# Performance work log

Measured on AMD Instinct MI355X. Metric: run time of the kernel, lower is better.

The kernel has to match this reference:

```python
import jax, jax.numpy as jnp
from jax import lax

D_MODEL = 2048
BATCH = 8
SEQ = 2048
DEPTH = 2
DEC_BATCH = 128
DEC_SEQ = 4
PAST_LEN = 8192

N_A_LAYERS = DEPTH // 2
N_B_LAYERS = DEPTH - N_A_LAYERS
N_META = 16
A_HEADS = 4
A_DV = D_MODEL // A_HEADS
A_DK = A_DV // 2
A_CHUNK = 128
A_GATE_CAP = 15.0
A_IN_COLS = 2 * A_HEADS * A_DK + 2 * A_HEADS * A_DV + 2 * A_HEADS
B_HEADS = 32
B_DH = D_MODEL // B_HEADS
B_KV_HEADS = 4
B_GROUP = B_HEADS // B_KV_HEADS
WINDOW = 128
B_BLOCK = 128
D_FF = ((8 * D_MODEL // 3 + 255) // 256) * 256
EPS = 1e-6


def rms_norm(x, g):
    xf = x.astype(jnp.float32)
    y = xf * lax.rsqrt(jnp.mean(xf * xf, axis=-1, keepdims=True) + EPS)
    return (y * g.astype(jnp.float32)).astype(x.dtype)


def swiglu_ffn(x, w_in, w_out):
    g, u = jnp.split(x @ w_in, 2, axis=-1)
    return (jax.nn.silu(g) * u) @ w_out


def alibi_slopes():
    h = jnp.arange(1, B_HEADS + 1, dtype=jnp.float32)
    return jnp.exp2(-8.0 * h / B_HEADS).reshape(B_KV_HEADS, B_GROUP)


def mlstm_project(xn, w_in, b_gate):
    bsz, t = xn.shape[0], xn.shape[1]
    p = xn @ w_in
    qk = A_HEADS * A_DK
    hv = A_HEADS * A_DV
    cuts = [qk, 2 * qk, 2 * qk + hv, 2 * qk + 2 * hv, 2 * qk + 2 * hv + A_HEADS]
    q, k, v, o, ig, fg = jnp.split(p, cuts, axis=-1)
    q = q.reshape(bsz, t, A_HEADS, A_DK)
    k = k.reshape(bsz, t, A_HEADS, A_DK) * (A_DK ** -0.5)
    v = v.reshape(bsz, t, A_HEADS, A_DV)
    gates = jnp.concatenate([ig, fg], axis=-1).astype(jnp.float32) + b_gate.astype(jnp.float32)
    gates = A_GATE_CAP * jnp.tanh(gates / A_GATE_CAP)
    ig, fg = jnp.split(gates, 2, axis=-1)
    return q, k, v, o, ig, jax.nn.log_sigmoid(fg)


def mlstm_chunk(carry, inp):
    c_prev, n_prev, m_prev = carry
    q, k, v, ig, log_f = inp
    q = q.astype(jnp.float32)
    k = k.astype(jnp.float32)
    v = v.astype(jnp.float32)
    L = q.shape[1]
    b = jnp.cumsum(log_f, axis=1).transpose(0, 2, 1)
    igt = ig.transpose(0, 2, 1)
    causal = jnp.tril(jnp.ones((L, L), dtype=bool))
    d_log = jnp.where(causal, b[..., :, None] - b[..., None, :] + igt[..., None, :], -jnp.inf)
    inter_log = b + m_prev[..., None]
    m_t = jnp.maximum(inter_log, jnp.max(d_log, axis=-1))
    w_intra = jnp.exp(d_log - m_t[..., None])
    w_inter = jnp.exp(inter_log - m_t)
    s = jnp.einsum('blhd,bshd->bhls', q, k) * w_intra
    num = jnp.einsum('bhls,bshv->bhlv', s, v) + w_inter[..., None] * jnp.einsum('blhd,bhdv->bhlv', q, c_prev)
    den = jnp.sum(s, axis=-1) + w_inter * jnp.einsum('blhd,bhd->bhl', q, n_prev)
    den = jnp.maximum(jnp.abs(den), jnp.exp(-m_t))
    h = (num / den[..., None]).transpose(0, 2, 1, 3)
    b_last = b[..., -1]
    w_log = b_last[..., None] - b + igt
    m_new = jnp.maximum(b_last + m_prev, jnp.max(w_log, axis=-1))
    w_state = jnp.exp(w_log - m_new[..., None])
    decay = jnp.exp(b_last + m_prev - m_new)
    c_new = decay[..., None, None] * c_prev + jnp.einsum('bhs,bshd,bshv->bhdv', w_state, k, v)
    n_new = decay[..., None] * n_prev + jnp.einsum('bhs,bshd->bhd', w_state, k)
    return (c_new, n_new, m_new), h


def mlstm_prompt(q, k, v, ig, log_f):
    bsz = q.shape[0]
    zero = (jnp.zeros((bsz, A_HEADS, A_DK, A_DV), jnp.float32),
            jnp.zeros((bsz, A_HEADS, A_DK), jnp.float32),
            jnp.zeros((bsz, A_HEADS), jnp.float32))
    arrs = (q, k, v, ig, log_f)
    carry, h_meta = mlstm_chunk(zero, tuple(a[:, :N_META] for a in arrs))

    def to_chunks(a):
        r = a[:, N_META:]
        nc = r.shape[1] // A_CHUNK
        return jnp.moveaxis(r.reshape((bsz, nc, A_CHUNK) + r.shape[2:]), 1, 0)

    carry, h_seq = lax.scan(mlstm_chunk, carry, tuple(to_chunks(a) for a in arrs))
    h_seq = jnp.moveaxis(h_seq, 0, 1).reshape(bsz, -1, A_HEADS, A_DV)
    return jnp.concatenate([h_meta, h_seq], axis=1), carry


def mlstm_out(h, o, head_gain, w_out, dtype):
    hn = h * lax.rsqrt(jnp.mean(h * h, axis=-1, keepdims=True) + EPS)
    hn = hn.reshape(h.shape[0], h.shape[1], A_HEADS * A_DV) * head_gain.astype(jnp.float32)
    return (hn * jax.nn.sigmoid(o.astype(jnp.float32))).astype(dtype) @ w_out


def shared_kv(h, kv_norm, w_kv, k_norm):
    xn = rms_norm(h, kv_norm)
    kv = (xn @ w_kv).reshape(h.shape[0], h.shape[1], 2, B_KV_HEADS, B_DH)
    return rms_norm(kv[:, :, 0], k_norm), kv[:, :, 1]


def b_queries(xn, w_q, q_norm):
    q = (xn @ w_q).reshape(xn.shape[0], xn.shape[1], B_KV_HEADS, B_GROUP, B_DH)
    return rms_norm(q, q_norm)


def sink_attention(q, k, v, valid, dist, sinks):
    slopes = alibi_slopes()
    s = jnp.einsum('bnqgrd,bnkgd->bngrqk', q, k).astype(jnp.float32) * (B_DH ** -0.5)
    s = s - slopes[None, None, :, :, None, None] * dist[None, :, None, None]
    s = jnp.where(valid[None, :, None, None], s, -jnp.inf)
    sink = sinks.astype(jnp.float32)[None, None, :, :, None]
    mx = jnp.maximum(jnp.max(s, axis=-1), sink)
    p = jnp.exp(s - mx[..., None])
    den = jnp.sum(p, axis=-1) + jnp.exp(sink - mx)
    return jnp.einsum('bngrqk,bnkgd->bnqgrd', p / den[..., None], v.astype(jnp.float32))


def window_attn_prompt(q, k, v, sinks):
    bsz, t = q.shape[0], q.shape[1]
    nb = -(-t // B_BLOCK)
    pad = nb * B_BLOCK - t
    qb = jnp.pad(q, ((0, 0), (0, pad), (0, 0), (0, 0), (0, 0))).reshape(bsz, nb, B_BLOCK, B_KV_HEADS, B_GROUP, B_DH)
    kp = jnp.pad(k, ((0, 0), (B_BLOCK, pad), (0, 0), (0, 0))).reshape(bsz, nb + 1, B_BLOCK, B_KV_HEADS, B_DH)
    vp = jnp.pad(v, ((0, 0), (B_BLOCK, pad), (0, 0), (0, 0))).reshape(bsz, nb + 1, B_BLOCK, B_KV_HEADS, B_DH)
    meta_shape = (bsz, nb, N_META, B_KV_HEADS, B_DH)
    keys = jnp.concatenate([jnp.broadcast_to(k[:, None, :N_META], meta_shape), kp[:, :-1], kp[:, 1:]], axis=2)
    vals = jnp.concatenate([jnp.broadcast_to(v[:, None, :N_META], meta_shape), vp[:, :-1], vp[:, 1:]], axis=2)
    blk = jnp.arange(nb)[:, None]
    t_pos = blk * B_BLOCK + jnp.arange(B_BLOCK)[None, :]
    s_band = (blk - 1) * B_BLOCK + jnp.arange(2 * B_BLOCK)[None, :]
    s_meta = jnp.broadcast_to(jnp.arange(N_META)[None, :], (nb, N_META))
    s_all = jnp.concatenate([s_meta, s_band], axis=1)
    is_meta = jnp.concatenate([jnp.ones((N_META,), bool), jnp.zeros((2 * B_BLOCK,), bool)])
    rel = t_pos[:, :, None] - s_all[:, None, :]
    band_ok = (rel >= 0) & (rel < WINDOW) & (s_all[:, None, :] >= 0) & (s_all[:, None, :] < t)
    valid = jnp.where(is_meta[None, None, :], rel >= WINDOW, band_ok)
    dist = jnp.minimum(rel, WINDOW).astype(jnp.float32)
    o = sink_attention(qb, keys, vals, valid, dist, sinks)
    return o.reshape(bsz, nb * B_BLOCK, B_HEADS * B_DH)[:, :t]


def window_attn_sample(q, k_new, v_new, k_meta, v_meta, k_win, v_win, sinks):
    bsz, s_len = q.shape[0], q.shape[1]
    keys = jnp.concatenate([k_meta, k_win, k_new.astype(k_win.dtype)], axis=1)[:, None]
    vals = jnp.concatenate([v_meta, v_win, v_new.astype(v_win.dtype)], axis=1)[:, None]
    t_pos = PAST_LEN + jnp.arange(s_len)
    s_all = jnp.concatenate([jnp.arange(N_META), PAST_LEN - WINDOW + jnp.arange(WINDOW), PAST_LEN + jnp.arange(s_len)])
    is_meta = jnp.concatenate([jnp.ones((N_META,), bool), jnp.zeros((WINDOW + s_len,), bool)])
    rel = t_pos[:, None] - s_all[None, :]
    valid = jnp.where(is_meta[None, :], rel >= WINDOW, (rel >= 0) & (rel < WINDOW))
    dist = jnp.minimum(rel, WINDOW).astype(jnp.float32)
    o = sink_attention(q[:, None], keys, vals, valid[None], dist[None], sinks)
    return o.reshape(bsz, s_len, B_HEADS * B_DH)


def trunk(h, a_mixer, make_kv, b_mixer, ffn_norm, w_ffn_in, w_ffn_out, mix_norm):
    a_states = []
    kv = None
    for layer in range(DEPTH):
        if layer == N_A_LAYERS:
            kv = make_kv(h)
        h = h + 0.5 * swiglu_ffn(rms_norm(h, ffn_norm[layer, 0]), w_ffn_in[layer, 0], w_ffn_out[layer, 0])
        xn = rms_norm(h, mix_norm[layer])
        if layer < N_A_LAYERS:
            out, st = a_mixer(layer, xn)
            a_states.append(st)
        else:
            out = b_mixer(layer - N_A_LAYERS, xn, kv)
        h = h + out
        h = h + 0.5 * swiglu_ffn(rms_norm(h, ffn_norm[layer, 1]), w_ffn_in[layer, 1], w_ffn_out[layer, 1])
    return h, a_states, kv


def setup_inputs(seed: int = 0) -> dict:
    key = jax.random.key(seed)
    ks = jax.random.split(key, 32)

    def nrm(k, shape, scale):
        return jax.random.normal(k, shape, jnp.float32) * scale

    f_bias = jnp.linspace(3.0, 6.0, A_HEADS, dtype=jnp.float32)[None, :] + nrm(ks[20], (N_A_LAYERS, A_HEADS), 0.1)
    i_bias = nrm(ks[21], (N_A_LAYERS, A_HEADS), 0.1)
    return {
        'x_prompt': nrm(ks[0], (BATCH, SEQ, D_MODEL), 1.0),
        'x_sample': nrm(ks[1], (DEC_BATCH, DEC_SEQ, D_MODEL), 1.0),
        'state_C': nrm(ks[2], (N_A_LAYERS, DEC_BATCH, A_HEADS, A_DK, A_DV), 0.1),
        'state_n': nrm(ks[3], (N_A_LAYERS, DEC_BATCH, A_HEADS, A_DK), 0.1),
        'state_m': nrm(ks[4], (N_A_LAYERS, DEC_BATCH, A_HEADS), 1.0),
        'cache_k_meta': nrm(ks[5], (DEC_BATCH, N_META, B_KV_HEADS, B_DH), 1.0),
        'cache_v_meta': nrm(ks[6], (DEC_BATCH, N_META, B_KV_HEADS, B_DH), 1.0),
        'cache_k_win': nrm(ks[7], (DEC_BATCH, WINDOW, B_KV_HEADS, B_DH), 1.0),
        'cache_v_win': nrm(ks[8], (DEC_BATCH, WINDOW, B_KV_HEADS, B_DH), 1.0),
        'meta_tokens': nrm(ks[9], (N_META, D_MODEL), 1.0),
        'ffn_norm': 1.0 + nrm(ks[10], (DEPTH, 2, D_MODEL), 0.02),
        'w_ffn_in': nrm(ks[11], (DEPTH, 2, D_MODEL, 2 * D_FF), D_MODEL ** -0.5),
        'w_ffn_out': nrm(ks[12], (DEPTH, 2, D_FF, D_MODEL), D_FF ** -0.5),
        'mix_norm': 1.0 + nrm(ks[13], (DEPTH, D_MODEL), 0.02),
        'w_a_in': nrm(ks[14], (N_A_LAYERS, D_MODEL, A_IN_COLS), D_MODEL ** -0.5),
        'b_a_gate': jnp.concatenate([i_bias, f_bias], axis=-1),
        'a_head_norm': 1.0 + nrm(ks[15], (N_A_LAYERS, A_HEADS * A_DV), 0.02),
        'w_a_out': nrm(ks[16], (N_A_LAYERS, A_HEADS * A_DV, D_MODEL), (A_HEADS * A_DV) ** -0.5),
        'kv_norm': 1.0 + nrm(ks[17], (D_MODEL,), 0.02),
        'w_kv': nrm(ks[18], (D_MODEL, 2 * B_KV_HEADS * B_DH), D_MODEL ** -0.5),
        'k_norm': 1.0 + nrm(ks[19], (B_DH,), 0.02),
        'w_q': nrm(ks[22], (N_B_LAYERS, D_MODEL, B_HEADS * B_DH), D_MODEL ** -0.5),
        'q_norm': 1.0 + nrm(ks[23], (N_B_LAYERS, B_DH), 0.02),
        'sinks': nrm(ks[24], (N_B_LAYERS, B_HEADS), 0.5),
# ... rest of the reference not shown
```

## Files before the change

kernel.hip:

```cpp
#include <hip/hip_runtime.h>
#include <cstdio>
#include <cstdint>
namespace pg8 {
#define PG8_LAS __attribute__((address_space(3)))
typedef unsigned short bf16_t;
typedef short bf16x8 __attribute__((ext_vector_type(8)));
typedef float f32x4 __attribute__((ext_vector_type(4)));
typedef unsigned u32x4 __attribute__((ext_vector_type(4)));
constexpr int BM = 256, BK = 64, HALF = 128, HTB = HALF * BK * 2  , STAGE_BYTES = 8 * HTB, NXCD = 8, WGM = 8;

__host__ __device__ __forceinline__ int lds_byte(int r, int c) { const int st = (r >> 4) * 2 + (c >> 5), rr = r & 15, cc = c & 31, ob = rr * 64 + cc * 2; return st * 1024 + (ob ^ (((ob >> 9) & 1) << 5)); }
__host__ __device__ __forceinline__ void stage_rc(int b, int& R, int& C) { const int st = b / 1024, sb = b % 1024, swz = sb ^ (((sb >> 9) & 1) << 5); R = (st >> 1) * 16 + swz / 64; C = (st & 1) * 32 + (swz % 64) / 2; }
__host__ __device__ __forceinline__ int perm32(int rho) { const int n = rho >> 4, i = rho & 15; return 8 * (i >> 2) + 4 * n + (i & 3); }

struct Unit { int pm, pn; };
struct Gemm { const bf16_t* A; const bf16_t* Bt; int M, N, K; };

struct StaticOrder {
    int nM, nN, nwg, G, c;
    __host__ __device__ void init(int M, int N, int G_, int c_) { nM = M / BM; nN = N / BM; nwg = nM * nN; G = G_; c = c_; }
    __host__ __device__ bool next(int i, Unit& u) const {
        const long L = (long)i * G + c; if (L >= nwg) return false;
        int wgid = (int)L; { const int q = nwg / NXCD, r = nwg % NXCD, xcd = wgid % NXCD, off = wgid / NXCD; wgid = (xcd < r ? xcd * (q + 1) : r * (q + 1) + (xcd - r) * q) + off; }
        const int nig = WGM * nN, gid = wgid / nig, fm = gid * WGM, gsz = (nM - fm) < WGM ? (nM - fm) : WGM;
// ... 229 lines not shown
    if (threadIdx.x == 0) {
        unsigned* bar = b.bar;
        __builtin_amdgcn_s_waitcnt(0);
        unsigned nloc = b.st[0], nx = b.st[1];
        if (nloc == 0u) { xcd_barrier_complete(bar, b.x, nloc, nx); b.st[0] = nloc; b.st[1] = nx; }
        const unsigned old = xb_add(&bar[XB_XSUB(b.x)], 1u);
        const unsigned gen = old / nloc;
        if (old + 1u == (gen + 1u) * nloc) {
            __builtin_amdgcn_fence(__ATOMIC_RELEASE, "agent");
            asm volatile("s_waitcnt vmcnt(0)" ::: "memory");
            const unsigned og = xb_add(&bar[XB_TOP], 1u);
            const unsigned tg = og / nx;
            if (og + 1u == (tg + 1u) * nx) xb_add(&bar[XB_TOPGEN], 1u);
            else XB_SPIN(xb_ld(&bar[XB_TOPGEN]) == tg, bar);
            __builtin_amdgcn_fence(__ATOMIC_ACQUIRE, "agent");
            xb_add(&bar[XB_XGEN(b.x)], 1u);
            asm volatile("s_waitcnt vmcnt(0)" ::: "memory");
        } else {
            XB_SPIN(xb_ld(&bar[XB_XGEN(b.x)]) == gen, bar);
            __builtin_amdgcn_fence(__ATOMIC_ACQUIRE, "agent");
            asm volatile("s_waitcnt vmcnt(0)" ::: "memory");
        }
    }
    __syncthreads();
}

__device__ __forceinline__ float row_rscale(const float* ssq, int row, int fq) {
    const f32x4* p = (const f32x4*)(ssq + (size_t)row * 32 + 8 * fq);
    const f32x4 a = p[0], b = p[1];
    float s = ((a.x + a.y) + (a.z + a.w)) + ((b.x + b.y) + (b.z + b.w));
    s += __shfl_xor(s, 16); s += __shfl_xor(s, 32);
    return rsqrtf(s * (1.0f / DM) + EPS);
}
__device__ __forceinline__ float silu_f(float g) { return g * __builtin_amdgcn_rcpf(1.0f + __expf(-g)); }

struct EpiSwiglu {
    static constexpr bool PERM = true, AFTER_DRAIN = false;
    bf16* O; const float* ssq;
    __device__ __forceinline__ void operator()(const f32x4 (&acc)[2][2][4][2], const pg8::Unit& u, int wr, int wc, int fr, int fq) const {
        const int row0 = u.pm * 256 + wr * 64 + fr, col0 = u.pn * 128 + wc * 32 + 8 * fq;
#pragma unroll
        for (int ai = 0; ai < 2; ++ai)
#pragma unroll
            for (int m = 0; m < 4; ++m) {
                const int row = row0 + ai * 128 + m * 16;
                const float r = row_rscale(ssq, row, fq);
                float o[8];
#pragma unroll
                for (int n = 0; n < 2; ++n)
#pragma unroll
                    for (int j = 0; j < 4; ++j) o[4 * n + j] = silu_f(acc[ai][0][m][n][j] * r) * (acc[ai][1][m][n][j] * r);
                v4u w; w.x = pk2(o[0], o[1]); w.y = pk2(o[2], o[3]); w.z = pk2(o[4], o[5]); w.w = pk2(o[6], o[7]);
                *(v4u*)(O + (size_t)row * DFF + col0) = w;
            }
    }
};
template <bool FINAL> struct EpiResid {
    static constexpr bool PERM = true, AFTER_DRAIN = false;
    float* H; bf16* AB; float* ssq; float sc; float* out;
    __device__ __forceinline__ void operator()(const f32x4 (&acc)[2][2][4][2], const pg8::Unit& u, int wr, int wc, int fr, int fq) const {
        const int row0 = u.pm * 256 + wr * 64 + fr, col0 = u.pn * 256 + wc * 32 + 8 * fq;
#pragma unroll
        for (int ai = 0; ai < 2; ++ai)
#pragma unroll
            for (int m = 0; m < 4; ++m) {
                const int row = row0 + ai * 128 + m * 16;
                const float* hp = H + (size_t)row * DM + col0;
                float ss = 0.f;
                float* op = nullptr;
                if (FINAL) {
                    if (row < MPR) { const int b = row / TP, t = row - b * TP; if (t >= NMETA) op = out + O_YP + ((size_t)b * SEQ + (t - NMETA)) * DM + col0; }
                    else if (row < MREAL) op = out + O_YS + (size_t)(row - MPR) * DM + col0;
                }
#pragma unroll
                for (int bj = 0; bj < 2; ++bj) {
                    const f32x4 h0 = *(const f32x4*)(hp + bj * 128), h1 = *(const f32x4*)(hp + bj * 128 + 4);
                    const f32x4 n0 = h0 + acc[ai][bj][m][0] * sc, n1 = h1 + acc[ai][bj][m][1] * sc;
                    if (FINAL) { if (op) { *(f32x4*)(op + bj * 128) = n0; *(f32x4*)(op + bj * 128 + 4) = n1; } }
                    else {
                        *(f32x4*)(H + (size_t)row * DM + col0 + bj * 128) = n0; *(f32x4*)(H + (size_t)row * DM + col0 + bj * 128 + 4) = n1;
                        v4u w; w.x = pk2(n0[0], n0[1]); w.y = pk2(n0[2], n0[3]); w.z = pk2(n1[0], n1[1]); w.w = pk2(n1[2], n1[3]);
                        *(v4u*)(AB + (size_t)row * DM + col0 + bj * 128) = w;
                        ss += (n0[0] * n0[0] + n0[1] * n0[1]) + (n0[2] * n0[2] + n0[3] * n0[3]) + (n1[0] * n1[0] + n1[1] * n1[1]) + (n1[2] * n1[2] + n1[3] * n1[3]);
                    }
                }
                if (!FINAL) { ss += __shfl_xor(ss, 16); ss += __shfl_xor(ss, 32); if (fq == 0) ssq[(size_t)row * 32 + u.pn * 4 + wc] = ss; }
            }
    }
};
struct EpiQkvo {
    static constexpr bool PERM = true, AFTER_DRAIN = false;
    bf16* O; const float* ssq; float* gates; const float* bias;
    __device__ __forceinline__ void operator()(const f32x4 (&acc)[2][2][4][2], const pg8::Unit& u, int wr, int wc, int fr, int fq) const {
        const int row0 = u.pm * 256 + wr * 64 + fr, col0 = u.pn * 256 + wc * 32 + 8 * fq;
        const bool gate_tile = (u.pn == NAIN / 256);
        f32x4 bi = (f32x4){0.f, 0.f, 0.f, 0.f}, bf = bi;
        if (gate_tile) { bi = *(const f32x4*)bias; bf = *(const f32x4*)(bias + 4); }
#pragma unroll
        for (int ai = 0; ai < 2; ++ai)
#pragma unroll
            for (int m = 0; m < 4; ++m) {
                const int row = row0 + ai * 128 + m * 16;
                const float r = row_rscale(ssq, row, fq);
                if (!gate_tile) {
#pragma unroll
                    for (int bj = 0; bj < 2; ++bj) { const f32x4 v0 = acc[ai][bj][m][0] * r, v1 = acc[ai][bj][m][1] * r;
                        v4u w; w.x = pk2(v0[0], v0[1]); w.y = pk2(v0[2], v0[3]); w.z = pk2(v1[0], v1[1]); w.w = pk2(v1[2], v1[3]);
                        *(v4u*)(O + (size_t)row * NAIN + col0 + bj * 128) = w; }
                } else if (wc == 0 && fq == 0) {
                    const f32x4 xi = acc[ai][0][m][0] * r + bi, xf = acc[ai][0][m][1] * r + bf;
                    f32x4 gi, gf;
#pragma unroll
                    for (int j = 0; j < 4; ++j) { gi[j] = 15.0f * tanhf(xi[j] * (1.0f / 15.0f)); const float c = 15.0f * tanhf(xf[j] * (1.0f / 15.0f));
                        gf[j] = fminf(c, 0.f) - log1pf(expf(-fabsf(c))); }
                    *(f32x4*)(gates + (size_t)row * 8) = gi; *(f32x4*)(gates + (size_t)row * 8 + 4) = gf;
                }
            }
    }
};
struct EpiHead {
    static constexpr bool PERM = true, AFTER_DRAIN = false;
    bf16* O0; int ld0; bf16* O1; int ld1; int norm_tiles; const float* ssq; const float* gain; float post;
    __device__ __forceinline__ void operator()(const f32x4 (&acc)[2][2][4][2], const pg8::Unit& u, int wr, int wc, int fr, int fq) const {
        const int row0 = u.pm * 256 + wr * 64 + fr;
        const bool normed = u.pn < norm_tiles;
        bf16* base = normed ? O0 + (size_t)u.pn * 256 : O1 + (size_t)(u.pn - norm_tiles) * 256;
        const int ld = normed ? ld0 : ld1;
        f32x4 gn[2][2];
#pragma unroll
        for (int bj = 0; bj < 2; ++bj)
#pragma unroll
            for (int n = 0; n < 2; ++n) gn[bj][n] = normed ? *(const f32x4*)(gain + 32 * bj + 8 * fq + 4 * n) * post : (f32x4){1.f, 1.f, 1.f, 1.f};
#pragma unroll
        for (int ai = 0; ai < 2; ++ai)
#pragma unroll
            for (int m = 0; m < 4; ++m) {
                const int row = row0 + ai * 128 + m * 16;
                const float r = row_rscale(ssq, row, fq);
                f32x4 x[2][2]; float ms = 0.f;
#pragma unroll
                for (int bj = 0; bj < 2; ++bj)
#pragma unroll
                    for (int n = 0; n < 2; ++n) { x[bj][n] = acc[ai][bj][m][n] * r; const f32x4 q = x[bj][n] * x[bj][n]; ms += (q[0] + q[1]) + (q[2] + q[3]); }
                ms += __shfl_xor(ms, 16); ms += __shfl_xor(ms, 32);
                const float inv = normed ? rsqrtf(ms * (1.0f / 64.0f) + EPS) : 1.0f;
#pragma unroll
                for (int bj = 0; bj < 2; ++bj) { const f32x4 v0 = x[bj][0] * inv * gn[bj][0], v1 = x[bj][1] * inv * gn[bj][1];
                    v4u w; w.x = pk2(v0[0], v0[1]); w.y = pk2(v0[2], v0[3]); w.z = pk2(v1[0], v1[1]); w.w = pk2(v1[2], v1[3]);
                    *(v4u*)(base + (size_t)row * ld + wc * 64 + 32 * bj + 8 * fq) = w; }
            }
    }
};

__device__ __forceinline__ void cvt_item(const float* W, int ldw, int col0, int nvalid, int K, const float* gain, float scale, bf16* dst, int drow0, int k0, LAS float* scr, int lane) {
    const int nl = lane & 31, kh = lane >> 5;
#pragma unroll 8
    for (int i = 0; i < 32; ++i) { const int kk = 2 * i + kh; float v = 0.f;
        if (nl < nvalid) { v = W[(size_t)(k0 + kk) * ldw + col0 + nl] * scale; if (gain) v *= gain[k0 + kk]; }
        scr[kk * 33 + nl] = v; }
    LDS_WAIT(); asm volatile("" ::: "memory");
    const int c = lane & 7;
#pragma unroll
    for (int j = 0; j < 4; ++j) { const int n = (lane >> 3) + 8 * j; const LAS float* s = scr + (8 * c) * 33 + n;
        v4u o; o.x = pk2(s[0 * 33], s[1 * 33]); o.y = pk2(s[2 * 33], s[3 * 33]); o.z = pk2(s[4 * 33], s[5 * 33]); o.w = pk2(s[6 * 33], s[7 * 33]);
        *(v4u*)(dst + (size_t)(drow0 + n) * K + k0 + 8 * c) = o; }
    LDS_WAIT(); asm volatile("" ::: "memory");
}
struct Args { const float* in[25]; float* out; unsigned char* ws; };
enum { I_XP = 0, I_XS, I_SC, I_SN, I_SM, I_CKM, I_CVM, I_CKW, I_CVW, I_META, I_FFNN, I_WFI, I_WFO, I_MIXN, I_WAI, I_BAG, I_AHN, I_WAO, I_KVN, I_WKV, I_KN, I_WQ, I_QN, I_SINK, I_WBO };

__device__ __forceinline__ void p0_prologue(const Args& a, LAS unsigned char* lds, int gw, int NGW, int wave, int lane) {
    LAS float* scr = (LAS float*)(lds + wave * 16384);
    unsigned char* ws = a.ws;
    constexpr int IT_W1 = (DM / 64) * (2 * DFF / 32), IT_W2 = (DFF / 64) * (DM / 32), IT_AIN = (DM / 64) * (NAIN_PAD / 32), IT_SQ = (DM / 64) * (DM / 32), IT_KV = (DM / 64) * (512 / 32);
    constexpr int NITEMS = 4 * IT_W1 + 4 * IT_W2 + IT_AIN + IT_SQ + IT_KV + IT_SQ + IT_SQ;
    for (int it = gw; it < NITEMS; it += NGW) {
        int r = it;
        if (r < 4 * IT_W1) {
            const int f = r / IT_W1; r -= f * IT_W1; const int nblk = 2 * DFF / 32, kb = r / nblk, nb = r % nblk, n0 = 32 * nb, tile = n0 >> 8, within = n0 & 255;
            const int col0 = within < 128 ? 128 * tile + within : DFF + 128 * tile + (within - 128);
            cvt_item(a.in[I_WFI] + (size_t)f * DM * 2 * DFF, 2 * DFF, col0, 32, DM, a.in[I_FFNN] + f * DM, 1.0f, (bf16*)(ws + WS_W1 + f * SZ_W1), n0, 64 * kb, scr, lane); continue; }
        r -= 4 * IT_W1;
        if (r < 4 * IT_W2) {
            const int f = r / IT_W2; r -= f * IT_W2; const int nblk = DM / 32, kb = r / nblk, nb = r % nblk;
            cvt_item(a.in[I_WFO] + (size_t)f * DFF * DM, DM, 32 * nb, 32, DFF, nullptr, 1.0f, (bf16*)(ws + WS_W2 + f * SZ_W2), 32 * nb, 64 * kb, scr, lane); continue; }
        r -= 4 * IT_W2;
        if (r < IT_AIN) {
            const int nblk = NAIN_PAD / 32, kb = r / nblk, nb = r % nblk, n0 = 32 * nb;
            const int nvalid = n0 < NAIN ? 32 : (n0 == NAIN ? 8 : 0); const float sc = (n0 >= 1024 && n0 < 2048) ? 0.0625f : 1.0f;
            cvt_item(a.in[I_WAI], NAIN + 8, n0 < NAIN ? n0 : NAIN, nvalid, DM, a.in[I_MIXN], sc, (bf16*)(ws + WS_WAIN), n0, 64 * kb, scr, lane); continue; }
        r -= IT_AIN;
        if (r < IT_SQ) { const int nblk = DM / 32, kb = r / nblk, nb = r % nblk;
            cvt_item(a.in[I_WAO], DM, 32 * nb, 32, DM, nullptr, 1.0f, (bf16*)(ws + WS_WAOUT), 32 * nb, 64 * kb, scr, lane); continue; }
        r -= IT_SQ;
        if (r < IT_KV) { const int nblk = 512 / 32, kb = r / nblk, nb = r % nblk, n0 = 32 * nb, tile = n0 >> 8, within = n0 & 255, bj = within >> 7, wc = (within >> 5) & 3;
            cvt_item(a.in[I_WKV], 512, 256 * tile + 64 * wc + 32 * bj, 32, DM, a.in[I_KVN], 1.0f, (bf16*)(ws + WS_WKV), n0, 64 * kb, scr, lane); continue; }
        r -= IT_KV;
        if (r < IT_SQ) { const int nblk = DM / 32, kb = r / nblk, nb = r % nblk, n0 = 32 * nb, tile = n0 >> 8, within = n0 & 255, bj = within >> 7, wc = (within >> 5) & 3;
            cvt_item(a.in[I_WQ], DM, 256 * tile + 64 * wc + 32 * bj, 32, DM, a.in[I_MIXN] + DM, 1.0f, (bf16*)(ws + WS_WQ), n0, 64 * kb, scr, lane); continue; }
        r -= IT_SQ;
        { const int nblk = DM / 32, kb = r / nblk, nb = r % nblk;
          cvt_item(a.in[I_WBO], DM, 32 * nb, 32, DM, nullptr, 1.0f, (bf16*)(ws + WS_WBO), 32 * nb, 64 * kb, scr, lane); }
    }
    float* H = (float*)(ws + WS_H); bf16* AB = (bf16*)(ws + WS_AB); float* SSQ = (float*)(ws + WS_SSQ);
    for (int row = gw; row < MP; row += NGW) {
        const float* src = nullptr;
        if (row < MPR) { const int b = row / TP, t = row - b * TP; src = t < NMETA ? a.in[I_META] + (size_t)t * DM : a.in[I_XP] + ((size_t)b * SEQ + (t - NMETA)) * DM; }
        else if (row < MREAL) src = a.in[I_XS] + (size_t)(row - MPR) * DM;
        float ss = 0.f;
#pragma unroll
        for (int j = 0; j < 4; ++j) {
            f32x4 v0 = (f32x4){0.f, 0.f, 0.f, 0.f}, v1 = v0;
            if (src) { v0 = *(const f32x4*)(src + 512 * j + 8 * lane); v1 = *(const f32x4*)(src + 512 * j + 8 * lane + 4); }
            *(f32x4*)(H + (size_t)row * DM + 512 * j + 8 * lane) = v0; *(f32x4*)(H + (size_t)row * DM + 512 * j + 8 * lane + 4) = v1;
            v4u w; w.x = pk2(v0[0], v0[1]); w.y = pk2(v0[2], v0[3]); w.z = pk2(v1[0], v1[1]); w.w = pk2(v1[2], v1[3]);
            *(v4u*)(AB + (size_t)row * DM + 512 * j + 8 * lane) = w;
            ss += (v0[0] * v0[0] + v0[1] * v0[1]) + (v0[2] * v0[2] + v0[3] * v0[3]) + (v1[0] * v1[0] + v1[1] * v1[1]) + (v1[2] * v1[2] + v1[3] * v1[3]);
        }
        ss = wave_sum(ss);
        if (lane < 32) SSQ[(size_t)row * 32 + lane] = lane == 0 ? ss : 0.f;
    }
}

constexpr int ML_KN = 0, ML_KNS = 272, ML_KT = 34816, ML_KTS = 272, ML_VT = 69632, ML_VTS = 272, ML_CTB = ML_VT + 80 * 272  , ML_CTBS = 528, ML_GA = ML_CTB + 80 * 528  ;
static_assert(ML_GA + 2816 <= SCR_BYTES, "mLSTM LDS map");

#define ML_HALF(DH) do { \
    _Pragma("unroll") for (int jb = 0; jb < 8; ++jb) _Pragma("unroll") for (int ks = 0; ks < 4; ++ks) { \
        const bf16x8 af = *(const LAS bf16x8*)(lds + ML_KN + (16 * jb + i16) * ML_KNS + (32 * ks + 8 * g) * 2); as_[jb] = MFMA16(af, qf[4 * (DH) + ks], as_[jb]); } \
    _Pragma("unroll") for (int vb = 0; vb < 5; ++vb) accC[DH][vb] = accC[DH][vb] * decay; \
    _Pragma("unroll") for (int ks = 0; ks < 4; ++ks) { \
        const bf16x8 bfr = *(const LAS bf16x8*)(lds + ML_KT + (16 * wave + i16) * ML_KTS + (32 * ks + 8 * g) * 2); \
        _Pragma("unroll") for (int vb = 0; vb < 5; ++vb) { const bf16x8 afr = *(const LAS bf16x8*)(lds + ML_VT + (16 * vb + i16) * ML_VTS + (32 * ks + 8 * g) * 2); accC[DH][vb] = MFMA16(afr, bfr, accC[DH][vb]); } } \
} while (0)
#define ML_PUT_CTB(DH) do { _Pragma("unroll") for (int vb = 0; vb < 5; ++vb) _Pragma("unroll") for (int r = 0; r < 4; ++r) \
    *(LAS bf16*)(lds + ML_CTB + (16 * vb + 4 * g + r) * ML_CTBS + (128 * (DH) + 16 * wave + i16) * 2) = (bf16)(pk2(accC[DH][vb][r], 0.f) & 0xffffu); } while (0)
#define ML_LOAD_K(DH) do { _Pragma("unroll") for (int it = 0; it < 2; ++it) { const int dc = wave + 8 * it; \
    const bf16* kp = QKVO + (rowbase + 2 * lane) * NAIN + 1024 + h * ADK + 128 * (DH) + 8 * dc; \
    const v4u r0 = *(const v4u*)kp, r1 = *(const v4u*)(kp + NAIN); \
    *(LAS v4u*)(lds + ML_KN + (2 * lane) * ML_KNS + 16 * dc) = r0; *(LAS v4u*)(lds + ML_KN + (2 * lane + 1) * ML_KNS + 16 * dc) = r1; \
    const float w0 = ga[512 + 2 * lane], w1 = ga[512 + 2 * lane + 1]; \
    _Pragma("unroll") for (int e = 0; e < 8; ++e) *(LAS unsigned*)(lds + ML_KT + (8 * dc + e) * ML_KTS + 4 * lane) = pk2(__uint_as_float(bfel(r0, e) << 16) * w0, __uint_as_float(bfel(r1, e) << 16) * w1); } } while (0)

__device__ __forceinline__ void mlstm_prompt_unit(LAS unsigned char* lds, const bf16* QKVO, const float* GATES, float* HM, float* HSSQ, float* out, int b, int h, int j, int tid, int wave, int lane) {
    const int i16 = lane & 15, g = lane >> 4;
    LAS float* ga = (LAS float*)(lds + ML_GA);
    f32x4 accC[2][5];
#pragma unroll
    for (int dh = 0; dh < 2; ++dh)
#pragma unroll
        for (int vb = 0; vb < 5; ++vb) accC[dh][vb] = (f32x4){0.f, 0.f, 0.f, 0.f};
    __syncthreads();
    for (int o = tid * 16; o < 80 * ML_CTBS; o += 512 * 16) *(LAS v4u*)(lds + ML_CTB + o) = (v4u){0u, 0u, 0u, 0u};
    for (int o = tid; o < 16 * 64; o += 512) { const int rr = o >> 6, cc = o & 63; *(LAS unsigned*)(lds + ML_VT + (64 + rr) * ML_VTS + cc * 4) = rr == 0 ? 0x3F803F80u : 0u; }
    float m_prev = 0.f;
    for (int c = 0; c < 17; ++c) {
        const int tok0 = c == 0 ? 0 : NMETA + 128 * (c - 1), nvalid = c == 0 ? NMETA : 128;
        const size_t rowbase = (size_t)b * TP + tok0;
        __syncthreads();
        bf16x8 qf[8];
        { const bf16* qp = QKVO + (rowbase + 16 * wave + i16) * NAIN + h * ADK + 8 * g;
#pragma unroll
          for (int ks = 0; ks < 8; ++ks) qf[ks] = *(const bf16x8*)(qp + 32 * ks); }
        if (wave == 0) {
            const int t0 = 2 * lane, t1 = t0 + 1;
            float ig0 = -1e30f, ig1 = -1e30f, lf0 = 0.f, lf1 = 0.f;
            if (t0 < nvalid) { const float* gp = GATES + (rowbase + t0) * 8; ig0 = gp[h]; lf0 = gp[4 + h]; }
            if (t1 < nvalid) { const float* gp = GATES + (rowbase + t1) * 8; ig1 = gp[h]; lf1 = gp[4 + h]; }
            const float c1 = lf0 + lf1; float sc = c1;
#pragma unroll
            for (int o = 1; o < 64; o <<= 1) { const float t = __shfl_up(sc, o); if (lane >= o) sc += t; }
            const float excl = sc - c1, b0 = excl + lf0, b1 = excl + c1;
            const float a0 = ig0 - b0, a1 = ig1 - b1;
            float smx = fmaxf(a0, a1);
#pragma unroll
            for (int o = 1; o < 64; o <<= 1) { const float t = __shfl_up(smx, o); if (lane >= o) smx = fmaxf(smx, t); }
            float exm = __shfl_up(smx, 1); if (lane == 0) exm = -INFINITY;
            const float p0 = fmaxf(exm, a0), p1 = fmaxf(p0, a1);
            const float pm0 = fmaxf(m_prev, p0), pm1 = fmaxf(m_prev, p1);
            const float Mx = fmaxf(m_prev, __shfl(smx, 63)), blast = __shfl(b1, 63);
            ga[t0] = a0; ga[t1] = a1; ga[128 + t0] = pm0; ga[128 + t1] = pm1;
            ga[256 + t0] = __expf(m_prev - pm0); ga[256 + t1] = __expf(m_prev - pm1);
            ga[384 + t0] = __expf(-(b0 + pm0)); ga[384 + t1] = __expf(-(b1 + pm1));
            ga[512 + t0] = __expf(a0 - Mx); ga[512 + t1] = __expf(a1 - Mx);
            if (lane == 0) ga[640] = __expf(m_prev - Mx);
            m_prev = blast + Mx;
        }
        __syncthreads();
        {
            const bf16* vp = QKVO + (rowbase + 2 * lane) * NAIN + 2048 + h * ADV + 64 * j + 8 * wave;
            const v4u r0 = *(const v4u*)vp, r1 = *(const v4u*)(vp + NAIN);
#pragma unroll
            for (int e = 0; e < 8; ++e) *(LAS unsigned*)(lds + ML_VT + (8 * wave + e) * ML_VTS + 4 * lane) = bfel(r0, e) | (bfel(r1, e) << 16);
        }
        ML_LOAD_K(0);
        __syncthreads();
        const float decay = ga[640];
        f32x4 aqc[5], as_[8];
#pragma unroll
        for (int vb = 0; vb < 5; ++vb) { aqc[vb] = (f32x4){0.f, 0.f, 0.f, 0.f};
#pragma unroll
            for (int ks = 0; ks < 8; ++ks) { const bf16x8 bfr = *(const LAS bf16x8*)(lds + ML_CTB + (16 * vb + i16) * ML_CTBS + (32 * ks + 8 * g) * 2); aqc[vb] = MFMA16(qf[ks], bfr, aqc[vb]); } }
#pragma unroll
        for (int jb = 0; jb < 8; ++jb) as_[jb] = (f32x4){0.f, 0.f, 0.f, 0.f};
        ML_HALF(0);
        __syncthreads();
        ML_PUT_CTB(0);
        ML_LOAD_K(1);
        __syncthreads();
        ML_HALF(1);
        ML_PUT_CTB(1);
        const int tl = 16 * wave + i16; const float pmt = ga[128 + tl];
        bf16x8 pf[4];
#pragma unroll
        for (int kk = 0; kk < 4; ++kk) { float pv[8];
#pragma unroll
            for (int hb = 0; hb < 2; ++hb) { const int jb = 2 * kk + hb; const f32x4 av = *(const LAS f32x4*)(ga + 16 * jb + 4 * g);
#pragma unroll
                for (int r = 0; r < 4; ++r) { const int s = 16 * jb + 4 * g + r; const float wgt = (s <= tl) ? __expf(av[r] - pmt) : 0.f; pv[4 * hb + r] = as_[jb][r] * wgt; } }
            v4u w; w.x = pk2(pv[0], pv[1]); w.y = pk2(pv[2], pv[3]); w.z = pk2(pv[4], pv[5]); w.w = pk2(pv[6], pv[7]); pf[kk] = __builtin_bit_cast(bf16x8, w); }
        f32x4 apv[5];
#pragma unroll
        for (int vb = 0; vb < 5; ++vb) { apv[vb] = (f32x4){0.f, 0.f, 0.f, 0.f};
#pragma unroll
            for (int kk = 0; kk < 4; ++kk) { const LAS unsigned char* vp = lds + ML_VT + (16 * vb + i16) * ML_VTS + (32 * kk + 4 * g) * 2;
                const v2u lo = *(const LAS v2u*)vp, hi = *(const LAS v2u*)(vp + 32); const v4u w = (v4u){lo.x, lo.y, hi.x, hi.y};
                apv[vb] = MFMA16(pf[kk], __builtin_bit_cast(bf16x8, w), apv[vb]); } }
        const f32x4 wi4 = *(const LAS f32x4*)(ga + 256 + 16 * wave + 4 * g), ef4 = *(const LAS f32x4*)(ga + 384 + 16 * wave + 4 * g);
#pragma unroll
        for (int r = 0; r < 4; ++r) { const int tr = 16 * wave + 4 * g + r; const float wi = wi4[r];
            float den = apv[4][r] + wi * aqc[4][r]; den = __shfl(den, lane & 48); den = fmaxf(fabsf(den), ef4[r]);
            const float inv = 1.0f / den; float ss = 0.f; const bool ok = tr < nvalid;
#pragma unroll
            for (int vb = 0; vb < 4; ++vb) { const float hv = (apv[vb][r] + wi * aqc[vb][r]) * inv; ss += hv * hv;
                if (ok) HM[(rowbase + tr) * DM + h * ADV + 64 * j + 16 * vb + i16] = hv; }
            ss += __shfl_xor(ss, 1); ss += __shfl_xor(ss, 2); ss += __shfl_xor(ss, 4); ss += __shfl_xor(ss, 8);
            if (ok && i16 == 0) HSSQ[(rowbase + tr) * 32 + h * 8 + j] = ss; }
    }
    const size_t bh = (size_t)b * AH + h;
#pragma unroll
    for (int dh = 0; dh < 2; ++dh) { const int d = 128 * dh + 16 * wave + i16;
#pragma unroll
        for (int vb = 0; vb < 4; ++vb) *(f32x4*)(out + O_CP + (bh * ADK + d) * ADV + 64 * j + 16 * vb + 4 * g) = accC[dh][vb];
        if (j == 0 && g == 0) out[O_NP + bh * ADK + d] = accC[dh][4][0]; }
    if (j == 0 && tid == 0) out[O_MP + bh] = m_prev;
}

__device__ __forceinline__ void mlstm_sample_unit(LAS unsigned char* lds, const bf16* QKVO, const float* GATES, const float* stC, const float* stN, const float* stM,
                                                  float* HM, float* HSSQ, float* out, int b, int h, int tid, int wave, int lane) {
    LAS float* qT = (LAS float*)lds;
    LAS float* wkT = (LAS float*)(lds + 4096);
    LAS float* qN = (LAS float*)(lds + 8192);
    LAS float* kN = (LAS float*)(lds + 12288);
    LAS float* dots = (LAS float*)(lds + 16384);
    LAS float* red = (LAS float*)(lds + 16640);
// ... 282 lines not shown
```

Baseline: 6.742 ms.

## Vectorize and double-buffer fp32-to-bf16 weight conversion in prologue

The weight conversion prologue now processes 64x64 tiles instead of 32-column tiles. Each lane issues 16-byte vector loads, and the gain and scale multiply moves to the store side with one vector gain load per lane. A software pipeline loads the next item into registers while the current one is transposed through LDS and written out, so global load latency overlaps with the store. This costs many more registers (two 16-entry f32x4 buffers) and a slightly larger per-wave LDS scratch stride, which could hurt occupancy or overrun the LDS budget.

```diff
diff --git a/kernel.hip b/kernel.hip
--- a/kernel.hip
+++ b/kernel.hip
@@ -405,55 +405,69 @@
     }
 };
 
-__device__ __forceinline__ void cvt_item(const float* W, int ldw, int col0, int nvalid, int K, const float* gain, float scale, bf16* dst, int drow0, int k0, LAS float* scr, int lane) {
-    const int nl = lane & 31, kh = lane >> 5;
-#pragma unroll 8
-    for (int i = 0; i < 32; ++i) { const int kk = 2 * i + kh; float v = 0.f;
-        if (nl < nvalid) { v = W[(size_t)(k0 + kk) * ldw + col0 + nl] * scale; if (gain) v *= gain[k0 + kk]; }
-        scr[kk * 33 + nl] = v; }
-    LDS_WAIT(); asm volatile("" ::: "memory");
-    const int c = lane & 7;
-#pragma unroll
-    for (int j = 0; j < 4; ++j) { const int n = (lane >> 3) + 8 * j; const LAS float* s = scr + (8 * c) * 33 + n;
-        v4u o; o.x = pk2(s[0 * 33], s[1 * 33]); o.y = pk2(s[2 * 33], s[3 * 33]); o.z = pk2(s[4 * 33], s[5 * 33]); o.w = pk2(s[6 * 33], s[7 * 33]);
-        *(v4u*)(dst + (size_t)(drow0 + n) * K + k0 + 8 * c) = o; }
-    LDS_WAIT(); asm volatile("" ::: "memory");
-}
 struct Args { const float* in[25]; float* out; unsigned char* ws; };
 enum { I_XP = 0, I_XS, I_SC, I_SN, I_SM, I_CKM, I_CVM, I_CKW, I_CVW, I_META, I_FFNN, I_WFI, I_WFO, I_MIXN, I_WAI, I_BAG, I_AHN, I_WAO, I_KVN, I_WKV, I_KN, I_WQ, I_QN, I_SINK, I_WBO };
+struct CvtItem { const float* lp; const float* gain; bf16* dp; int ldw; int valid; float scale; int K; };
+constexpr int IT_W1 = (DM / 64) * (2 * DFF / 64), IT_W2 = (DFF / 64) * (DM / 64), IT_AIN = (DM / 64) * (NAIN_PAD / 64), IT_SQ = (DM / 64) * (DM / 64), IT_KV = (DM / 64) * (512 / 64);
+constexpr int CVT_NITEMS = 4 * IT_W1 + 4 * IT_W2 + IT_AIN + IT_SQ + IT_KV + IT_SQ + IT_SQ;
+__device__ __forceinline__ CvtItem cvt_decode(const Args& a, int it, int lane) {
+    unsigned char* ws = a.ws; const int l16 = lane & 15, q = lane >> 4, nl = 4 * l16;
+    CvtItem c; c.valid = 1; c.scale = 1.0f; c.gain = nullptr;
+    int r = it, kb, n0, col; const float* W; bf16* dst;
+    if (r < 4 * IT_W1) { const int f = r / IT_W1; r -= f * IT_W1; const int nblk = 2 * DFF / 64; kb = r / nblk; n0 = 64 * (r % nblk); const int tile = n0 >> 8, within = (n0 & 255) + nl;
+        col = within < 128 ? 128 * tile + within : DFF + 128 * tile + (within - 128);
+        W = a.in[I_WFI] + (size_t)f * DM * 2 * DFF; c.ldw = 2 * DFF; c.K = DM; c.gain = a.in[I_FFNN] + f * DM; dst = (bf16*)(ws + WS_W1 + f * SZ_W1); }
+    else if ((r -= 4 * IT_W1) < 4 * IT_W2) { const int f = r / IT_W2; r -= f * IT_W2; const int nblk = DM / 64; kb = r / nblk; n0 = 64 * (r % nblk); col = n0 + nl;
+        W = a.in[I_WFO] + (size_t)f * DFF * DM; c.ldw = DM; c.K = DFF; dst = (bf16*)(ws + WS_W2 + f * SZ_W2); }
+    else if ((r -= 4 * IT_W2) < IT_AIN) { const int nblk = NAIN_PAD / 64; kb = r / nblk; n0 = 64 * (r % nblk); col = n0 + nl;
+        c.valid = col < NAIN + 8 ? 1 : 0; if (!c.valid) col = 0; c.scale = (n0 >= 1024 && n0 < 2048) ? 0.0625f : 1.0f;
+        W = a.in[I_WAI]; c.ldw = NAIN + 8; c.K = DM; c.gain = a.in[I_MIXN]; dst = (bf16*)(ws + WS_WAIN); }
+    else if ((r -= IT_AIN) < IT_SQ) { const int nblk = DM / 64; kb = r / nblk; n0 = 64 * (r % nblk); col = n0 + nl; W = a.in[I_WAO]; c.ldw = DM; c.K = DM; dst = (bf16*)(ws + WS_WAOUT); }
+    else if ((r -= IT_SQ) < IT_KV) { const int nblk = 512 / 64; kb = r / nblk; n0 = 64 * (r % nblk); const int d = n0 + nl, tile = d >> 8, within = d & 255, bj = within >> 7, wc = (within >> 5) & 3;
+        col = 256 * tile + 64 * wc + 32 * bj + (within & 31); W = a.in[I_WKV]; c.ldw = 512; c.K = DM; c.gain = a.in[I_KVN]; dst = (bf16*)(ws + WS_WKV); }
+    else if ((r -= IT_KV) < IT_SQ) { const int nblk = DM / 64; kb = r / nblk; n0 = 64 * (r % nblk); const int d = n0 + nl, tile = d >> 8, within = d & 255, bj = within >> 7, wc = (within >> 5) & 3;
+        col = 256 * tile + 64 * wc + 32 * bj + (within & 31); W = a.in[I_WQ]; c.ldw = DM; c.K = DM; c.gain = a.in[I_MIXN] + DM; dst = (bf16*)(ws + WS_WQ); }
+    else { r -= IT_SQ; const int nblk = DM / 64; kb = r / nblk; n0 = 64 * (r % nblk); col = n0 + nl; W = a.in[I_WBO]; c.ldw = DM; c.K = DM; dst = (bf16*)(ws + WS_WBO); }
+    c.lp = W + (size_t)(64 * kb + q) * c.ldw + col;
+    if (c.gain) c.gain += 64 * kb;
+    c.dp = dst + (size_t)n0 * c.K + 64 * kb;
+    return c;
+}
+__device__ __forceinline__ void cvt_load(const CvtItem& c, f32x4 (&r)[16]) {
+#pragma unroll
+    for (int i = 0; i < 16; ++i) r[i] = c.valid ? *(const f32x4*)(c.lp + (size_t)(4 * i) * c.ldw) : (f32x4){0.f, 0.f, 0.f, 0.f};
+}
+__device__ __forceinline__ void cvt_store(const CvtItem& c, const f32x4 (&r)[16], LAS float* scr, int lane) {
+    const int l16 = lane & 15, q = lane >> 4;
+#pragma unroll
+    for (int i = 0; i < 16; ++i) { LAS float* s = scr + (4 * i + q) * 65 + 4 * l16; s[0] = r[i][0]; s[1] = r[i][1]; s[2] = r[i][2]; s[3] = r[i][3]; }
+    LDS_WAIT(); asm volatile("" ::: "memory");
+    const int ch = lane & 7;
+    f32x4 g0 = (f32x4){c.scale, c.scale, c.scale, c.scale}, g1 = g0;
+    if (c.gain) { g0 = *(const f32x4*)(c.gain + 8 * ch) * c.scale; g1 = *(const f32x4*)(c.gain + 8 * ch + 4) * c.scale; }
+#pragma unroll
+    for (int j = 0; j < 8; ++j) { const int n = (lane >> 3) + 8 * j; const LAS float* s = scr + (8 * ch) * 65 + n;
+        v4u o; o.x = pk2(s[0 * 65] * g0[0], s[1 * 65] * g0[1]); o.y = pk2(s[2 * 65] * g0[2], s[3 * 65] * g0[3]); o.z = pk2(s[4 * 65] * g1[0], s[5 * 65] * g1[1]); o.w = pk2(s[6 * 65] * g1[2], s[7 * 65] * g1[3]);
+        *(v4u*)(c.dp + (size_t)n * c.K + 8 * ch) = o; }
+    LDS_WAIT(); asm volatile("" ::: "memory");
+}
 
 __device__ __forceinline__ void p0_prologue(const Args& a, LAS unsigned char* lds, int gw, int NGW, int wave, int lane) {
-    LAS float* scr = (LAS float*)(lds + wave * 16384);
+    LAS float* scr = (LAS float*)(lds + wave * 16640);
     unsigned char* ws = a.ws;
-    constexpr int IT_W1 = (DM / 64) * (2 * DFF / 32), IT_W2 = (DFF / 64) * (DM / 32), IT_AIN = (DM / 64) * (NAIN_PAD / 32), IT_SQ = (DM / 64) * (DM / 32), IT_KV = (DM / 64) * (512 / 32);
-    constexpr int NITEMS = 4 * IT_W1 + 4 * IT_W2 + IT_AIN + IT_SQ + IT_KV + IT_SQ + IT_SQ;
-    for (int it = gw; it < NITEMS; it += NGW) {
-        int r = it;
-        if (r < 4 * IT_W1) {
-            const int f = r / IT_W1; r -= f * IT_W1; const int nblk = 2 * DFF / 32, kb = r / nblk, nb = r % nblk, n0 = 32 * nb, tile = n0 >> 8, within = n0 & 255;
-            const int col0 = within < 128 ? 128 * tile + within : DFF + 128 * tile + (within - 128);
-            cvt_item(a.in[I_WFI] + (size_t)f * DM * 2 * DFF, 2 * DFF, col0, 32, DM, a.in[I_FFNN] + f * DM, 1.0f, (bf16*)(ws + WS_W1 + f * SZ_W1), n0, 64 * kb, scr, lane); continue; }
-        r -= 4 * IT_W1;
-        if (r < 4 * IT_W2) {
-            const int f = r / IT_W2; r -= f * IT_W2; const int nblk = DM / 32, kb = r / nblk, nb = r % nblk;
-            cvt_item(a.in[I_WFO] + (size_t)f * DFF * DM, DM, 32 * nb, 32, DFF, nullptr, 1.0f, (bf16*)(ws + WS_W2 + f * SZ_W2), 32 * nb, 64 * kb, scr, lane); continue; }
-        r -= 4 * IT_W2;
-        if (r < IT_AIN) {
-            const int nblk = NAIN_PAD / 32, kb = r / nblk, nb = r % nblk, n0 = 32 * nb;
-            const int nvalid = n0 < NAIN ? 32 : (n0 == NAIN ? 8 : 0); const float sc = (n0 >= 1024 && n0 < 2048) ? 0.0625f : 1.0f;
-            cvt_item(a.in[I_WAI], NAIN + 8, n0 < NAIN ? n0 : NAIN, nvalid, DM, a.in[I_MIXN], sc, (bf16*)(ws + WS_WAIN), n0, 64 * kb, scr, lane); continue; }
-        r -= IT_AIN;
-        if (r < IT_SQ) { const int nblk = DM / 32, kb = r / nblk, nb = r % nblk;
-            cvt_item(a.in[I_WAO], DM, 32 * nb, 32, DM, nullptr, 1.0f, (bf16*)(ws + WS_WAOUT), 32 * nb, 64 * kb, scr, lane); continue; }
-        r -= IT_SQ;
-        if (r < IT_KV) { const int nblk = 512 / 32, kb = r / nblk, nb = r % nblk, n0 = 32 * nb, tile = n0 >> 8, within = n0 & 255, bj = within >> 7, wc = (within >> 5) & 3;
-            cvt_item(a.in[I_WKV], 512, 256 * tile + 64 * wc + 32 * bj, 32, DM, a.in[I_KVN], 1.0f, (bf16*)(ws + WS_WKV), n0, 64 * kb, scr, lane); continue; }
-        r -= IT_KV;
-        if (r < IT_SQ) { const int nblk = DM / 32, kb = r / nblk, nb = r % nblk, n0 = 32 * nb, tile = n0 >> 8, within = n0 & 255, bj = within >> 7, wc = (within >> 5) & 3;
-            cvt_item(a.in[I_WQ], DM, 256 * tile + 64 * wc + 32 * bj, 32, DM, a.in[I_MIXN] + DM, 1.0f, (bf16*)(ws + WS_WQ), n0, 64 * kb, scr, lane); continue; }
-        r -= IT_SQ;
-        { const int nblk = DM / 32, kb = r / nblk, nb = r % nblk;
-          cvt_item(a.in[I_WBO], DM, 32 * nb, 32, DM, nullptr, 1.0f, (bf16*)(ws + WS_WBO), 32 * nb, 64 * kb, scr, lane); }
+    {
+        f32x4 r0[16], r1[16]; int it = gw;
+        if (it < CVT_NITEMS) {
+            CvtItem c0 = cvt_decode(a, it, lane); CvtItem c1 = cvt_decode(a, it, lane); cvt_load(c0, r0);
+            for (;;) {
+                it += NGW; const bool h1 = it < CVT_NITEMS; if (h1) { c1 = cvt_decode(a, it, lane); cvt_load(c1, r1); }
+                cvt_store(c0, r0, scr, lane);
+                if (!h1) break;
+                it += NGW; const bool h0 = it < CVT_NITEMS; if (h0) { c0 = cvt_decode(a, it, lane); cvt_load(c0, r0); }
+                cvt_store(c1, r1, scr, lane);
+                if (!h0) break;
+            }
+        }
     }
     float* H = (float*)(ws + WS_H); bf16* AB = (bf16*)(ws + WS_AB); float* SSQ = (float*)(ws + WS_SSQ);
     for (int row = gw; row < MP; row += NGW) {
```

Measured after the change: 6.488 ms. -3.8%, faster.
